# Performance work log

Hardware: AMD Instinct MI355X
Metric: run time of the kernel (lower is better)

Reference implementation:

```python
import math
import jax, jax.numpy as jnp
from jax import lax

D_MODEL = 2048
BATCH = 32
SEQ = 256
DEPTH = 4
DEC_BATCH = 2
DEC_SEQ = 1024

GRID_W = 64
N_MIXERS = 2
N_GDN = (DEPTH + 1) // 2
N_POOL = DEPTH // 2
GDN_HEADS = 16
GDN_DK = 128
GDN_DV = 128
GDN_QK = GDN_HEADS * GDN_DK
GDN_VW = GDN_HEADS * GDN_DV
GDN_PROJ = 2 * GDN_QK + 2 * GDN_VW + 4 * GDN_HEADS
CONV_K = 5
CONV_PAD = CONV_K // 2
CHUNK = 64
POOL_WINDOWS = (2, 4, 8, 16)
POOL_GROUP = D_MODEL // len(POOL_WINDOWS)
D_FF = 128 * ((8 * D_MODEL // 3 + 127) // 128)
N_MOD = 9
RMS_EPS = 1e-6
L2_EPS = 1e-6
POS_BASE = 10000.0


def rmsnorm(x, g):
    xf = x.astype(jnp.float32)
    y = xf * lax.rsqrt(jnp.mean(xf * xf, axis=-1, keepdims=True) + RMS_EPS)
    return (y * g.astype(jnp.float32)).astype(x.dtype)


def mod_norm(x, mod, s, g):
    return rmsnorm(x, g) * (1 + mod[:, :, 3 * s + 1]) + mod[:, :, 3 * s]


def grid_pos_embed(n_tok, dtype):
    rows = n_tok // GRID_W
    idx = jnp.arange(rows * GRID_W)
    r = (idx // GRID_W).astype(jnp.float32)
    col = (idx % GRID_W).astype(jnp.float32)
    n_freq = D_MODEL // 4
    freqs = jnp.exp(-math.log(POS_BASE) * jnp.arange(n_freq, dtype=jnp.float32) / n_freq)
    ar = r[:, None] * freqs
    ac = col[:, None] * freqs
    return jnp.concatenate([jnp.sin(ar), jnp.cos(ar), jnp.sin(ac), jnp.cos(ac)], axis=-1).astype(dtype)


def swiglu(h, w_in, w_out):
    gu = jnp.einsum('btd,df->btf', h, w_in)
    gate, up = jnp.split(gu, 2, axis=-1)
    return jnp.einsum('btf,fd->btd', jax.nn.silu(gate) * up, w_out)


def centred_short_conv(u, w):
    t = u.shape[1]
    up = jnp.pad(u, ((0, 0), (CONV_PAD, CONV_PAD), (0, 0)))
    acc = up[:, 0:t] * w[0]
    for j in range(1, CONV_K):
        acc = acc + up[:, j:j + t] * w[j]
    return jax.nn.silu(acc)


def l2norm(x):
    return x * lax.rsqrt(jnp.sum(x * x, axis=-1, keepdims=True) + L2_EPS)


def gated_delta_chunked(q, k, v, g, beta, s0):
    b, t, h, _ = q.shape
    dv = v.shape[-1]
    n = t // CHUNK

    def blk(a):
        a = a.reshape((b, n, CHUNK, h) + a.shape[3:])
        return jnp.moveaxis(a, 3, 1)

    q, k, v, g, beta = blk(q), blk(k), blk(v), blk(g), blk(beta)
    gam = jnp.cumsum(g, axis=-1)
    diff = gam[..., :, None] - gam[..., None, :]
    idx = jnp.arange(CHUNK)
    incl = idx[:, None] >= idx[None, :]
    strict = idx[:, None] > idx[None, :]
    dec_incl = jnp.exp(jnp.where(incl, diff, -jnp.inf))
    dec_strict = jnp.where(strict, dec_incl, 0.0)
    a_kk = beta[..., None] * jnp.einsum('bhncd,bhnsd->bhncs', k, k) * dec_strict
    rhs_w = k * (beta * jnp.exp(gam))[..., None]
    rhs_u = v * beta[..., None]
    w_mat = lax.linalg.triangular_solve(a_kk, rhs_w, left_side=True, lower=True, unit_diagonal=True)
    u_mat = lax.linalg.triangular_solve(a_kk, rhs_u, left_side=True, lower=True, unit_diagonal=True)
    a_qk = jnp.einsum('bhncd,bhnsd->bhncs', q, k) * dec_incl
    q_g = q * jnp.exp(gam)[..., None]
    k_d = k * jnp.exp(gam[..., -1:] - gam)[..., None]
    c_dec = jnp.exp(gam[..., -1])
    xs = tuple(jnp.moveaxis(a, 2, 0) for a in (w_mat, u_mat, a_qk, q_g, k_d, c_dec))

    def step(s, inp):
        w_c, u_c, aqk_c, qg_c, kd_c, dec_c = inp
        v_new = u_c - jnp.einsum('bhcd,bhde->bhce', w_c, s)
        o_c = jnp.einsum('bhcd,bhde->bhce', qg_c, s) + jnp.einsum('bhcs,bhse->bhce', aqk_c, v_new)
        s = s * dec_c[..., None, None] + jnp.einsum('bhcd,bhce->bhde', kd_c, v_new)
        return s, o_c

    s_fin, o = lax.scan(step, s0, xs)
    o = jnp.transpose(o, (1, 0, 3, 2, 4)).reshape(b, t, h, dv)
    return o, s_fin


def gdn_mixer(h, s0, w_in, conv_w, a_log, dt_bias, norm_g, w_out):
    b, t, _ = h.shape
    f32 = jnp.float32
    proj = jnp.einsum('btd,dp->btp', h, w_in)
    qkv = centred_short_conv(proj[..., :2 * GDN_QK + GDN_VW], conv_w).astype(f32)
    q = l2norm(qkv[..., :GDN_QK].reshape(b, t, GDN_HEADS, GDN_DK)) * (GDN_DK ** -0.5)
    k = l2norm(qkv[..., GDN_QK:2 * GDN_QK].reshape(b, t, GDN_HEADS, GDN_DK))
    v = qkv[..., 2 * GDN_QK:].reshape(b, t, GDN_HEADS, GDN_DV)
    z = proj[..., 2 * GDN_QK + GDN_VW:2 * GDN_QK + 2 * GDN_VW].astype(f32).reshape(b, t, GDN_HEADS, GDN_DV)
    ab = proj[..., 2 * GDN_QK + 2 * GDN_VW:].astype(f32).reshape(b, t, 2, 2, GDN_HEADS)
    g = -jnp.exp(a_log.astype(f32)) * jax.nn.softplus(ab[..., 0, :] + dt_bias.astype(f32))
    beta = jax.nn.sigmoid(ab[..., 1, :])
    s0 = s0.astype(f32)
    o_f, s_f = gated_delta_chunked(q, k, v, g[:, :, 0], beta[:, :, 0], s0[:, 0])
    fl = lambda a: jnp.flip(a, axis=1)
    o_b, s_b = gated_delta_chunked(fl(q), fl(k), fl(v), fl(g[:, :, 1]), fl(beta[:, :, 1]), s0[:, 1])
    o = o_f + fl(o_b)
    o = o * lax.rsqrt(jnp.mean(o * o, axis=-1, keepdims=True) + RMS_EPS) * norm_g.astype(f32) * jax.nn.silu(z)
    out = jnp.einsum('btv,vd->btd', o.reshape(b, t, GDN_VW).astype(h.dtype), w_out)
    return out, jnp.stack([s_f, s_b], axis=1)


def pool_mixer(h, w, scale):
    b, t, _ = h.shape
    hf = h.astype(jnp.float32)
    cs = jnp.concatenate([jnp.zeros((b, 1, D_MODEL), jnp.float32), jnp.cumsum(hf, axis=1)], axis=1)
    pos = jnp.arange(t)
    outs = []
    for gi, win in enumerate(POOL_WINDOWS):
        lo = jnp.maximum(pos - win // 2, 0)
        hi = jnp.minimum(pos + win - win // 2, t)
        sl = slice(gi * POOL_GROUP, (gi + 1) * POOL_GROUP)
        csg = cs[..., sl]
        mean = (jnp.take(csg, hi, axis=1) - jnp.take(csg, lo, axis=1)) / (hi - lo).astype(jnp.float32)[None, :, None]
        outs.append(jnp.einsum('btc,cd->btd', (mean - hf[..., sl]).astype(h.dtype), w[gi]))
    return jnp.concatenate(outs, axis=-1) * scale


def setup_inputs(seed: int = 0) -> dict:
    key = jax.random.key(seed)
    ks = jax.random.split(key, 24)
    nrm = lambda k, shape, s: jax.random.normal(k, shape, jnp.float32) * s
    dt = jnp.exp(jax.random.uniform(ks[13], (N_GDN, 2, GDN_HEADS), jnp.float32, math.log(0.001), math.log(0.1)))
    return {
        'x_prompt': nrm(ks[0], (BATCH, SEQ, D_MODEL), 1.0),
        'x_sample': nrm(ks[1], (DEC_BATCH, DEC_SEQ, D_MODEL), 1.0),
        'state_gdn': nrm(ks[2], (DEC_BATCH, N_GDN, 2, GDN_HEADS, GDN_DK, GDN_DV), 0.5),
        'c': nrm(ks[3], (DEC_BATCH, D_MODEL), 1.0),
        'c_ctx': nrm(ks[4], (D_MODEL,), 1.0),
        'w_mod': nrm(ks[5], (DEPTH, D_MODEL, N_MOD * D_MODEL), 0.5 * D_MODEL ** -0.5),
        'b_mod': nrm(ks[6], (DEPTH, N_MOD * D_MODEL), 0.01),
        'norm_g': 1.0 + nrm(ks[7], (DEPTH, 3, D_MODEL), 0.02),
        'ffn_w_in': nrm(ks[8], (DEPTH, 2, D_MODEL, 2 * D_FF), D_MODEL ** -0.5),
        'ffn_w_out': nrm(ks[9], (DEPTH, 2, D_FF, D_MODEL), D_FF ** -0.5),
        'gdn_w_in': nrm(ks[10], (N_GDN, D_MODEL, GDN_PROJ), D_MODEL ** -0.5),
        'gdn_conv': nrm(ks[11], (N_GDN, CONV_K, 2 * GDN_QK + GDN_VW), CONV_K ** -0.5),
        'gdn_a_log': jnp.log(jax.random.uniform(ks[12], (N_GDN, 2, GDN_HEADS), jnp.float32, 1.0, 16.0)),
        'gdn_dt_bias': dt + jnp.log(-jnp.expm1(-dt)),
        'gdn_norm_g': 1.0 + nrm(ks[14], (N_GDN, GDN_DV), 0.02),
        'gdn_w_out': nrm(ks[15], (N_GDN, GDN_VW, D_MODEL), GDN_VW ** -0.5),
        'pool_w': nrm(ks[16], (N_POOL, len(POOL_WINDOWS), POOL_GROUP, POOL_GROUP), POOL_GROUP ** -0.5),
        'pool_scale': 1.0 + nrm(ks[17], (N_POOL, D_MODEL), 0.02),
        'final_g': 1.0 + nrm(ks[18], (D_MODEL,), 0.02),
    }


def reference(x_prompt, x_sample, state_gdn, c, c_ctx, w_mod, b_mod, norm_g, ffn_w_in, ffn_w_out,
              gdn_w_in, gdn_conv, gdn_a_log, gdn_dt_bias, gdn_norm_g, gdn_w_out, pool_w, pool_scale, final_g):
    xp = x_prompt
    xs = x_sample + grid_pos_embed(x_sample.shape[1], x_sample.dtype)[None]
    sc = jax.nn.silu(c)
    sctx = jax.nn.silu(c_ctx)[None]
    new_states = []
    for l in range(DEPTH):
        mp = (sctx @ w_mod[l] + b_mod[l]).reshape(1, 1, N_MOD, D_MODEL)
        ms = (sc @ w_mod[l] + b_mod[l]).reshape(-1, 1, N_MOD, D_MODEL)
        xp = xp + 0.5 * mp[:, :, 2] * swiglu(mod_norm(xp, mp, 0, norm_g[l, 0]), ffn_w_in[l, 0], ffn_w_out[l, 0])
        xs = xs + 0.5 * ms[:, :, 2] * swiglu(mod_norm(xs, ms, 0, norm_g[l, 0]), ffn_w_in[l, 0], ffn_w_out[l, 0])
        hp = mod_norm(xp, mp, 1, norm_g[l, 1])
        hs = mod_norm(xs, ms, 1, norm_g[l, 1])
        mi = l // N_MIXERS
        if l % N_MIXERS == 0:
            gw = (gdn_w_in[mi], gdn_conv[mi], gdn_a_log[mi], gdn_dt_bias[mi], gdn_norm_g[mi], gdn_w_out[mi])
            s_zero = jnp.zeros((xp.shape[0], 2, GDN_HEADS, GDN_DK, GDN_DV), jnp.float32)
            op, sp = gdn_mixer(hp, s_zero, *gw)
            os_, _ = gdn_mixer(hs, state_gdn[:, mi], *gw)
            new_states.append(sp)
        else:
            op = pool_mixer(hp, pool_w[mi], pool_scale[mi])
            os_ = pool_mixer(hs, pool_w[mi], pool_scale[mi])
        xp = xp + mp[:, :, 5] * op
        xs = xs + ms[:, :, 5] * os_
        xp = xp + 0.5 * mp[:, :, 8] * swiglu(mod_norm(xp, mp, 2, norm_g[l, 2]), ffn_w_in[l, 1], ffn_w_out[l, 1])
        xs = xs + 0.5 * ms[:, :, 8] * swiglu(mod_norm(xs, ms, 2, norm_g[l, 2]), ffn_w_in[l, 1], ffn_w_out[l, 1])
    y_prompt = rmsnorm(xp, final_g)
    y_sample = rmsnorm(xs, final_g)
    new_state_gdn = jnp.stack(new_states, axis=1).astype(state_gdn.dtype)
    return (y_prompt, y_sample, new_state_gdn)
```

## Files before the change

### kernel.hip

```cpp
#include <hip/hip_runtime.h>
#include <cstdio>
#include <cstdint>

#define GAS __attribute__((address_space(1)))
#define LAS __attribute__((address_space(3)))
typedef unsigned short bf16_t;
typedef short bf16x8 __attribute__((ext_vector_type(8)));
typedef short bf16x4 __attribute__((ext_vector_type(4)));
typedef float f32x4 __attribute__((ext_vector_type(4)));
typedef float f32x2 __attribute__((ext_vector_type(2)));
typedef unsigned u32x4 __attribute__((ext_vector_type(4)));
typedef unsigned u32x2 __attribute__((ext_vector_type(2)));

constexpr int D = 2048, NCTX = 8192, NLAT = 2048, MTOK = 10240, DEPTH = 4, DFF = 5504, NGU = 11008;
constexpr int NPROJ = 8256, NPROJ_PAD = 8448, NMOD = 9, NQKV = 6144, NMODC = NMOD * D;
constexpr int SEQ = 256, DSEQ = 1024, NB = 32, NDB = 2, HEADS = 16, DKV = 128, CHUNK = 64;
constexpr float RMS_EPS = 1e-6f, L2_EPS = 1e-6f;

constexpr size_t MiB = 1u << 20;
constexpr size_t WS_CTL = 0, CTL_ZERO_BYTES = 1 * MiB;
constexpr size_t WS_MODP = 1 * MiB;
constexpr size_t WS_MODS = 8 * MiB;
constexpr size_t WS_RSTD = 9 * MiB;
constexpr size_t WS_GG = 10 * MiB;
// ... 440 lines not shown
        for (int r = lo; r < hi; ++r) sum += *(const GAS f32x4*)(X + (size_t)r * D + col) * RS[r];
        for (int t = r0; t < r0 + 16; ++t) {
            const f32x4 own = *(const GAS f32x4*)(X + (size_t)t * D + col) * RS[t];
            const float inv = 1.0f / (float)(hi - lo);
            const f32x4 o = gs * (sum * inv - own);
            u32x2 w; w.x = cvt_pk_bf16(o.x, o.y); w.y = cvt_pk_bf16(o.z, o.w);
            *(GAS u32x2*)((GAS bf16_t*)(a.ws + WS_H) + (size_t)t * D + col) = w;
            if (t + half < s1) { sum += *(const GAS f32x4*)(X + (size_t)(t + half) * D + col) * RS[t + half]; ++hi; }
            if (t - half >= s0) { sum -= *(const GAS f32x4*)(X + (size_t)(t - half) * D + col) * RS[t - half]; ++lo; }
        }
    }
}

__device__ __forceinline__ void gdn_prep_phase(const Frame& F_in, const Args& a, int mi) {
    OPAQUE_FRAME(F);
    const GAS bf16_t* P = (const GAS bf16_t*)(a.ws + WS_P); GAS bf16_t* Q = (GAS bf16_t*)(a.ws + WS_QKV);
    const int ch8 = F.tid & 15, rr = F.tid >> 4;
    for (int unit = F.vcu; unit < 160 * 16; unit += F.G) {
        const int blk = unit >> 4, h = unit & 15, r0 = blk * 64;
        const int s0 = r0 < NCTX ? (r0 & ~(SEQ - 1)) : NCTX + ((r0 - NCTX) & ~(DSEQ - 1));
        const int s1 = s0 + (r0 < NCTX ? SEQ : DSEQ);
        if (F.tid < 128) {
            const int c = F.tid & 63, dir = F.tid >> 6, tok = r0 + c;
            const GAS float* ab = (const GAS float*)(a.ws + WS_AB) + (size_t)tok * 64 + dir * 32 + h;
            const float xa = ab[0] + a.gdn_dt_bias[(mi * 2 + dir) * 16 + h], xb = ab[16];
            const float sp = (xa > 20.f) ? xa : log1pf(expf(xa));
            const float g = -expf(a.gdn_a_log[(mi * 2 + dir) * 16 + h]) * sp;
            const float be = 1.0f / (1.0f + expf(-xb));
            __hip_atomic_store((GAS float*)(a.ws + WS_GG) + ((size_t)dir * MTOK + tok) * 16 + h, g, __ATOMIC_RELAXED, __HIP_MEMORY_SCOPE_AGENT);
            __hip_atomic_store((GAS float*)(a.ws + WS_GB) + ((size_t)dir * MTOK + tok) * 16 + h, be, __ATOMIC_RELAXED, __HIP_MEMORY_SCOPE_AGENT);
        }
#pragma unroll 1
        for (int ten = 0; ten < 3; ++ten) {
            const int chan = ten * D + h * DKV + ch8 * 8;
            float w[5][8];
#pragma unroll
            for (int j = 0; j < 5; ++j) { const GAS f32x4* wp = (const GAS f32x4*)((const GAS float*)a.gdn_conv + ((size_t)mi * 5 + j) * NQKV + chan); const f32x4 w0 = wp[0], w1 = wp[1];
                w[j][0] = w0.x; w[j][1] = w0.y; w[j][2] = w0.z; w[j][3] = w0.w; w[j][4] = w1.x; w[j][5] = w1.y; w[j][6] = w1.z; w[j][7] = w1.w; }
#pragma unroll
            for (int ps = 0; ps < 2; ++ps) {
                const int tok = r0 + rr + 32 * ps;
                float acc[8] = {0.f, 0.f, 0.f, 0.f, 0.f, 0.f, 0.f, 0.f};
#pragma unroll
                for (int j = 0; j < 5; ++j) { const int t = tok + j - 2;
                    u32x4 u = {0u, 0u, 0u, 0u}; if (t >= s0 && t < s1) u = *(const GAS u32x4*)(P + (size_t)t * 8192 + chan);
                    acc[0] = fmaf(bf_lo(u.x), w[j][0], acc[0]); acc[1] = fmaf(bf_hi(u.x), w[j][1], acc[1]); acc[2] = fmaf(bf_lo(u.y), w[j][2], acc[2]); acc[3] = fmaf(bf_hi(u.y), w[j][3], acc[3]);
                    acc[4] = fmaf(bf_lo(u.z), w[j][4], acc[4]); acc[5] = fmaf(bf_hi(u.z), w[j][5], acc[5]); acc[6] = fmaf(bf_lo(u.w), w[j][6], acc[6]); acc[7] = fmaf(bf_hi(u.w), w[j][7], acc[7]); }
                float ss = 0.f;
#pragma unroll
                for (int i = 0; i < 8; ++i) { acc[i] = silu_f(acc[i]); ss += acc[i] * acc[i]; }
                if (ten < 2) {
                    ss += __shfl_xor(ss, 1); ss += __shfl_xor(ss, 2); ss += __shfl_xor(ss, 4); ss += __shfl_xor(ss, 8);
                    float sc = 1.0f / sqrtf(ss + L2_EPS); if (ten == 0) sc *= 0.08838834764831845f;
#pragma unroll
                    for (int i = 0; i < 8; ++i) acc[i] *= sc;
                }
                u32x4 o; o.x = cvt_pk_bf16(acc[0], acc[1]); o.y = cvt_pk_bf16(acc[2], acc[3]); o.z = cvt_pk_bf16(acc[4], acc[5]); o.w = cvt_pk_bf16(acc[6], acc[7]);
                *(GAS u32x4*)(Q + (size_t)tok * NQKV + chan) = o;
            }
        }
    }
}
__device__ __forceinline__ void gdn_post_phase(const Frame& F_in, const Args& a, int mi) {
    OPAQUE_FRAME(F);
    const int gw = F.vcu * NWAVES + F.wave, NGW = F.G * NWAVES;
    const GAS float* O0 = (const GAS float*)(a.ws + WS_O); const GAS float* O1 = O0 + (size_t)MTOK * D;
    for (int m = gw; m < MTOK; m += NGW) {
#pragma unroll
        for (int j = 0; j < 8; ++j) {
            const int e0 = 4 * (F.lane + 64 * j);
            const f32x4 o = *(const GAS f32x4*)(O0 + (size_t)m * D + e0) + *(const GAS f32x4*)(O1 + (size_t)m * D + e0);
            float ss = (o.x * o.x + o.y * o.y) + (o.z * o.z + o.w * o.w);
            ss += __shfl_xor(ss, 1); ss += __shfl_xor(ss, 2); ss += __shfl_xor(ss, 4); ss += __shfl_xor(ss, 8); ss += __shfl_xor(ss, 16);
            const float r = 1.0f / sqrtf(ss * (1.0f / DKV) + RMS_EPS);
            const f32x4 ng = *(const GAS f32x4*)((const GAS float*)a.gdn_norm_g + mi * DKV + (e0 & 127));
            const u32x2 zz = *(const GAS u32x2*)((const GAS bf16_t*)(a.ws + WS_P) + (size_t)m * 8192 + NQKV + e0);
            f32x4 v = o * r * ng; v.x *= silu_f(bf_lo(zz.x)); v.y *= silu_f(bf_hi(zz.x)); v.z *= silu_f(bf_lo(zz.y)); v.w *= silu_f(bf_hi(zz.y));
            u32x2 w; w.x = cvt_pk_bf16(v.x, v.y); w.y = cvt_pk_bf16(v.z, v.w);
            *(GAS u32x2*)((GAS bf16_t*)(a.ws + WS_H) + (size_t)m * D + e0) = w;
        }
    }
}

constexpr int SC_Z = 0, SC_Q = 34816, SC_K = 52224, SC_V = 69632, SC_AKK = 88064, SC_TW = 106496, SC_TU = 115712, SC_AQK = 124928, SC_WN = 134144, SC_G = 151552, SC_XS = 153600;
__device__ __forceinline__ int off256(int row, int cb) { return row * 272 + cb; }
__device__ __forceinline__ int off128(int row, int cb) { return row * 144 + cb; }
__device__ __forceinline__ bf16x8 ldf256(LAS unsigned char* base, int row0, int ks, int fr, int fq) { return *(const LAS bf16x8*)(base + off256(row0 + fr, 64 * ks + 16 * fq)); }
__device__ __forceinline__ bf16x8 ldf128(LAS unsigned char* base, int row0, int ks, int fr, int fq) { return *(const LAS bf16x8*)(base + off128(row0 + fr, 64 * ks + 16 * fq)); }
__device__ __forceinline__ bf16x8 ldtr256(LAS unsigned char* base, int n0, int ks, int fr, int fq) {
    const int q = fr >> 2, p = fr & 3, r = 32 * ks + 8 * fq + q, cb = 2 * (n0 + 4 * p);
    const bf16x4 lo = __builtin_amdgcn_ds_read_tr16_b64_v4i16((LAS bf16x4*)(base + off256(r, cb)));
    const bf16x4 hi = __builtin_amdgcn_ds_read_tr16_b64_v4i16((LAS bf16x4*)(base + off256(r + 4, cb)));
    return __builtin_shufflevector(lo, hi, 0, 1, 2, 3, 4, 5, 6, 7);
}
#define MFMA16(a, b, c) __builtin_amdgcn_mfma_f32_16x16x32_bf16(a, b, c, 0, 0, 0)

__device__ __forceinline__ void scan_item(const Frame& F, const Args& a, int mi, int islat, int b, int h, int dir) {
    LAS unsigned char* L = F.lds;
    const int w = F.wave; int lane0 = F.lane; int tid0 = F.tid; asm volatile("" : "+v"(lane0), "+v"(tid0));
    const int T = islat ? DSEQ : SEQ, t0 = islat ? NCTX + b * DSEQ : b * SEQ, nchunk = T / CHUNK;
    const GAS bf16_t* Qc = (const GAS bf16_t*)(a.ws + WS_QKV);
    GAS float* Og = (GAS float*)(a.ws + WS_O) + (size_t)dir * MTOK * D;
    const GAS float* GGp = (const GAS float*)(a.ws + WS_GG) + (size_t)dir * MTOK * 16 + h;
    const GAS float* GBp = (const GAS float*)(a.ws + WS_GB) + (size_t)dir * MTOK * 16 + h;
    f32x4 accz[8];
    { const int fr = lane0 & 15, fq = lane0 >> 4;
    if (islat) {
        const GAS float* sp = (const GAS float*)a.state_gdn + ((((size_t)b * 2 + mi) * 2 + dir) * 16 + h) * (DKV * DKV);
#pragma unroll
        for (int dkt = 0; dkt < 8; ++dkt)
#pragma unroll
            for (int r = 0; r < 4; ++r) accz[dkt][r] = sp[(size_t)(16 * dkt + 4 * fq + r) * DKV + 16 * w + fr];
    } else {
#pragma unroll
        for (int dkt = 0; dkt < 8; ++dkt) accz[dkt] = (f32x4){0.f, 0.f, 0.f, 0.f};
    }
#pragma unroll
    for (int dkt = 0; dkt < 8; ++dkt) { u32x2 z; z.x = cvt_pk_bf16(accz[dkt][0], accz[dkt][1]); z.y = cvt_pk_bf16(accz[dkt][2], accz[dkt][3]);
        *(LAS u32x2*)(L + SC_Z + off256(16 * w + fr, 2 * (16 * dkt + 4 * fq))) = z; } }
    u32x4 pq[2], pk[2], pv[2]; float pg = 0.f, pb = 0.f;
#define SCAN_PREFETCH(nn) do { _Pragma("unroll") for (int ps = 0; ps < 2; ++ps) { const int c_ = rr + 32 * ps; const int tok_ = dir ? t0 + T - 1 - (64 * (nn) + c_) : t0 + 64 * (nn) + c_; \
            const GAS bf16_t* src_ = Qc + (size_t)tok_ * NQKV + h * DKV + ch8 * 8; pq[ps] = *(const GAS u32x4*)src_; pk[ps] = *(const GAS u32x4*)(src_ + D); pv[ps] = *(const GAS u32x4*)(src_ + 2 * D); } \
        if (w == 0) { const int tok_ = dir ? t0 + T - 1 - (64 * (nn) + lane) : t0 + 64 * (nn) + lane; pg = GGp[(size_t)tok_ * 16]; pb = GBp[(size_t)tok_ * 16]; } } while (0)
    { const int lane = lane0, ch8 = tid0 & 15, rr = tid0 >> 4; SCAN_PREFETCH(0); }

    for (int n = 0; n < nchunk; ++n) {
        LAS unsigned char *bZ = L + SC_Z, *bQ = L + SC_Q, *bK = L + SC_K, *bV = L + SC_V, *bAKK = L + SC_AKK, *bAQK = L + SC_AQK, *bWN = L + SC_WN, *bXS = L + SC_XS, *bG = L + SC_G;
        int lane = lane0, tid = tid0;
        asm volatile("" : "+v"(bZ), "+v"(bQ), "+v"(bK), "+v"(bV), "+v"(bAKK), "+v"(bAQK), "+v"(bWN), "+v"(bXS), "+v"(bG), "+v"(lane), "+v"(tid));
        const int fr = lane & 15, fq = lane >> 4, ch8 = tid & 15, rr = tid >> 4;
        LAS float* gam = (LAS float*)bG; LAS float* bet = gam + 64; LAS float* eg = gam + 128; LAS float* edl = gam + 192; LAS float* fwv = gam + 256; LAS float* fuv = gam + 320;
        if (w == 0) {
            float cs = pg;
#pragma unroll
            for (int o = 1; o < 64; o <<= 1) { const float t = __shfl_up(cs, o); if (lane >= o) cs += t; }
            const float last = __shfl(cs, 63);
            const float e = fast_exp(cs);
            gam[lane] = cs; bet[lane] = pb; eg[lane] = e; edl[lane] = fast_exp(last - cs); fwv[lane] = pb * e; fuv[lane] = pb;
        }
#pragma unroll
        for (int ps = 0; ps < 2; ++ps) { const int o = off256(rr + 32 * ps, ch8 * 16);
            *(LAS u32x4*)(bQ + o) = pq[ps]; *(LAS u32x4*)(bK + o) = pk[ps]; *(LAS u32x4*)(bV + o) = pv[ps]; }
        __syncthreads();
        if (n + 1 < nchunk) SCAN_PREFETCH(n + 1);
        {
            const int tsel = w >> 2, st = w & 3;
            bf16x8 af[4];
#pragma unroll
            for (int ks = 0; ks < 4; ++ks) af[ks] = ldf256(bK, 16 * st, ks, fr, fq);
            LAS unsigned char* Bsrc = tsel ? bQ : bK;
#pragma unroll
            for (int ct = 0; ct < 4; ++ct) {
                f32x4 acc = {0.f, 0.f, 0.f, 0.f};
                if (ct >= st) {
#pragma unroll
                    for (int ks = 0; ks < 4; ++ks) acc = MFMA16(af[ks], ldf256(Bsrc, 16 * ct, ks, fr, fq), acc);
                }
                const int c = 16 * ct + fr, s0 = 16 * st + 4 * fq;
                const float gc = gam[c], bc = bet[c];
                f32x4 o;
#pragma unroll
                for (int r = 0; r < 4; ++r) { const int s = s0 + r; const float e = fast_exp(gc - gam[s]);
                    o[r] = tsel ? ((c >= s) ? acc[r] * e : 0.f) : ((c > s) ? bc * acc[r] * e : 0.f); }
                if (tsel) { u32x2 wv; wv.x = cvt_pk_bf16(o[0], o[1]); wv.y = cvt_pk_bf16(o[2], o[3]); *(LAS u32x2*)(bAQK + off128(c, 2 * s0)) = wv; }
                else *(LAS f32x4*)(bAKK + c * 256 + s0 * 4) = o;
            }
        }
        __syncthreads();
        if (w == 0) {
            const int g = fq, j = fr;
            {
                LAS unsigned char* bb = bAKK + g * (16 * 256 + 64);
                float t[16]; t[0] = 0.f;
#define D1_BATCH(c_lo, c_hi) { f32x4 rv[16][4]; float aj[16]; \
                    _Pragma("unroll") for (int c = c_lo; c < c_hi; ++c) { aj[c] = *(const LAS float*)(bb + c * 256 + j * 4); \
                        _Pragma("unroll") for (int q = 0; q < 4; ++q) if (4 * q < c) rv[c][q] = *(const LAS f32x4*)(bb + c * 256 + q * 16); } \
                    _Pragma("unroll") for (int c = c_lo; c < c_hi; ++c) { float a0 = -aj[c], a1 = 0.f; \
                        _Pragma("unroll") for (int s = 0; s < c; ++s) { if (s & 1) a1 = fmaf(-rv[c][s >> 2][s & 3], t[s], a1); else a0 = fmaf(-rv[c][s >> 2][s & 3], t[s], a0); } \
                        t[c] = a0 + a1; } \
                    asm volatile("" : "+v"(t[c_hi - 1])); }
                D1_BATCH(1, 6) D1_BATCH(6, 11) D1_BATCH(11, 16)
#undef D1_BATCH
#pragma unroll
                for (int c = 0; c < 16; ++c) *(LAS float*)(bb + c * 256 + j * 4) = t[c];
                *(LAS float*)(bb + j * 256 + j * 4) = 1.0f;
            }
#define TA(r_, c_) (*(const LAS float*)(bAKK + (r_) * 256 + (c_) * 4))
#define XSA(r_, c_) (*(LAS float*)(bXS + (r_) * 128 + (c_) * 4))
#define MF32(a_, b_, c_) __builtin_amdgcn_mfma_f32_16x16x4f32(a_, b_, c_, 0, 0, 0)
            {
                f32x4 x0 = {0.f, 0.f, 0.f, 0.f}, x1 = x0;
#pragma unroll
                for (int kk = 0; kk < 4; ++kk) { x0 = MF32(TA(16 + j, 4 * kk + g), TA(4 * kk + g, j), x0); x1 = MF32(TA(48 + j, 32 + 4 * kk + g), TA(32 + 4 * kk + g, 32 + j), x1); }
#pragma unroll
                for (int r = 0; r < 4; ++r) { XSA(4 * g + r, j) = x0[r]; XSA(16 + 4 * g + r, j) = x1[r]; }
                f32x4 y0 = {0.f, 0.f, 0.f, 0.f}, y1 = y0;
#pragma unroll
                for (int kk = 0; kk < 4; ++kk) { y0 = MF32(TA(16 + j, 16 + 4 * kk + g), XSA(4 * kk + g, j), y0); y1 = MF32(TA(48 + j, 48 + 4 * kk + g), XSA(16 + 4 * kk + g, j), y1); }
#pragma unroll
                for (int r = 0; r < 4; ++r) { *(LAS float*)(bAKK + (16 + 4 * g + r) * 256 + j * 4) = -y0[r]; *(LAS float*)(bAKK + (48 + 4 * g + r) * 256 + (32 + j) * 4) = -y1[r]; }
            }
            {
                f32x4 y[2][2];
#pragma unroll
                for (int rt = 0; rt < 2; ++rt)
#pragma unroll
                    for (int ct = 0; ct < 2; ++ct) { y[rt][ct] = (f32x4){0.f, 0.f, 0.f, 0.f};
#pragma unroll
                        for (int kk = 4 * ct; kk < 8; ++kk) y[rt][ct] = MF32(TA(32 + 16 * rt + j, 4 * kk + g), TA(4 * kk + g, 16 * ct + j), y[rt][ct]); }
#pragma unroll
                for (int rt = 0; rt < 2; ++rt)
#pragma unroll
                    for (int ct = 0; ct < 2; ++ct)
#pragma unroll
                        for (int r = 0; r < 4; ++r) XSA(16 * rt + 4 * g + r, 16 * ct + j) = y[rt][ct][r];
                f32x4 z[2][2];
#pragma unroll
                for (int rt = 0; rt < 2; ++rt)
#pragma unroll
                    for (int ct = 0; ct < 2; ++ct) { z[rt][ct] = (f32x4){0.f, 0.f, 0.f, 0.f};
#pragma unroll
                        for (int kk = 0; kk < 4 * (rt + 1); ++kk) z[rt][ct] = MF32(TA(32 + 16 * rt + j, 32 + 4 * kk + g), XSA(4 * kk + g, 16 * ct + j), z[rt][ct]); }
#pragma unroll
                for (int rt = 0; rt < 2; ++rt)
#pragma unroll
                    for (int ct = 0; ct < 2; ++ct)
#pragma unroll
                        for (int r = 0; r < 4; ++r) *(LAS float*)(bAKK + (32 + 16 * rt + 4 * g + r) * 256 + (16 * ct + j) * 4) = -z[rt][ct][r];
            }
#undef TA
#undef XSA
#undef MF32
        }
        __syncthreads();
        f32x4 accu[4];
        {
            bf16x8 kt[2], vt[2];
#pragma unroll
            for (int ks = 0; ks < 2; ++ks) { kt[ks] = ldtr256(bK, 16 * w, ks, fr, fq); vt[ks] = ldtr256(bV, 16 * w, ks, fr, fq); }
#pragma unroll
            for (int ct = 0; ct < 4; ++ct) {
                f32x4 aw = {0.f, 0.f, 0.f, 0.f}; accu[ct] = (f32x4){0.f, 0.f, 0.f, 0.f};
#pragma unroll
                for (int ks = 0; ks < 2; ++ks) {
                    const LAS f32x4* tp = (const LAS f32x4*)(bAKK + (16 * ct + fr) * 256 + (32 * ks + 8 * fq) * 4);
                    const f32x4 t0v = tp[0], t1v = tp[1];
                    const LAS f32x4* fwp = (const LAS f32x4*)(fwv + 32 * ks + 8 * fq); const LAS f32x4* fup = (const LAS f32x4*)(fuv + 32 * ks + 8 * fq);
                    const f32x4 w0 = t0v * fwp[0], w1 = t1v * fwp[1], u0 = t0v * fup[0], u1 = t1v * fup[1];
                    u32x4 tw, tu; tw.x = cvt_pk_bf16(w0[0], w0[1]); tw.y = cvt_pk_bf16(w0[2], w0[3]); tw.z = cvt_pk_bf16(w1[0], w1[1]); tw.w = cvt_pk_bf16(w1[2], w1[3]);
                    tu.x = cvt_pk_bf16(u0[0], u0[1]); tu.y = cvt_pk_bf16(u0[2], u0[3]); tu.z = cvt_pk_bf16(u1[0], u1[1]); tu.w = cvt_pk_bf16(u1[2], u1[3]);
                    aw = MFMA16(kt[ks], __builtin_bit_cast(bf16x8, tw), aw); accu[ct] = MFMA16(__builtin_bit_cast(bf16x8, tu), vt[ks], accu[ct]);
                }
                u32x2 wv; wv.x = cvt_pk_bf16(-aw[0], -aw[1]); wv.y = cvt_pk_bf16(-aw[2], -aw[3]);
                *(LAS u32x2*)(bWN + off256(16 * ct + fr, 2 * (16 * w + 4 * fq))) = wv;
            }
        }
        __syncthreads();
        {
            bf16x8 zf[4];
#pragma unroll
            for (int ks = 0; ks < 4; ++ks) zf[ks] = ldf256(bZ, 16 * w, ks, fr, fq);
#pragma unroll
            for (int ct = 0; ct < 4; ++ct) {
#pragma unroll
                for (int ks = 0; ks < 4; ++ks) accu[ct] = MFMA16(ldf256(bWN, 16 * ct, ks, fr, fq), zf[ks], accu[ct]);
                const int c0 = 16 * ct + 4 * fq, dv = 16 * w + fr;
                const f32x4 ed = *(const LAS f32x4*)(edl + c0);
                u32x2 v1, v2; v1.x = cvt_pk_bf16(accu[ct][0], accu[ct][1]); v1.y = cvt_pk_bf16(accu[ct][2], accu[ct][3]);
                v2.x = cvt_pk_bf16(accu[ct][0] * ed[0], accu[ct][1] * ed[1]); v2.y = cvt_pk_bf16(accu[ct][2] * ed[2], accu[ct][3] * ed[3]);
                *(LAS u32x2*)(bV + off128(dv, 2 * c0)) = v1; *(LAS u32x2*)(bAKK + off128(dv, 2 * c0)) = v2;
            }
            bf16x8 vf[2], vd[2];
#pragma unroll
            for (int ks = 0; ks < 2; ++ks) { vf[ks] = ldf128(bV, 16 * w, ks, fr, fq); vd[ks] = ldf128(bAKK, 16 * w, ks, fr, fq); }
#pragma unroll
            for (int ct = 0; ct < 4; ++ct) {
                f32x4 ao = {0.f, 0.f, 0.f, 0.f};
#pragma unroll
                for (int ks = 0; ks < 4; ++ks) ao = MFMA16(zf[ks], ldf256(bQ, 16 * ct, ks, fr, fq), ao);
                const int c = 16 * ct + fr; ao = ao * eg[c];
#pragma unroll
                for (int ks = 0; ks < 2; ++ks) ao = MFMA16(vf[ks], ldf128(bAQK, 16 * ct, ks, fr, fq), ao);
                const int tok = dir ? t0 + T - 1 - (64 * n + c) : t0 + 64 * n + c;
                *(GAS f32x4*)(Og + (size_t)tok * D + h * DKV + 16 * w + 4 * fq) = ao;
            }
            const float cdec = eg[63];
#pragma unroll
            for (int dkt = 0; dkt < 8; ++dkt) {
                accz[dkt] = accz[dkt] * cdec;
#pragma unroll
                for (int ks = 0; ks < 2; ++ks) accz[dkt] = MFMA16(ldtr256(bK, 16 * dkt, ks, fr, fq), vd[ks], accz[dkt]);
                u32x2 z; z.x = cvt_pk_bf16(accz[dkt][0], accz[dkt][1]); z.y = cvt_pk_bf16(accz[dkt][2], accz[dkt][3]);
                *(LAS u32x2*)(bZ + off256(16 * w + fr, 2 * (16 * dkt + 4 * fq))) = z;
            }
        }
        __syncthreads();
    }
#undef SCAN_PREFETCH
    if (!islat) {
        const int fr = lane0 & 15, fq = lane0 >> 4;
        GAS float* sp = (GAS float*)a.out + (size_t)MTOK * D + ((((size_t)b * 2 + mi) * 2 + dir) * 16 + h) * (DKV * DKV);
#pragma unroll
        for (int dkt = 0; dkt < 8; ++dkt)
#pragma unroll
            for (int r = 0; r < 4; ++r) sp[(size_t)(16 * dkt + 4 * fq + r) * DKV + 16 * w + fr] = accz[dkt][r];
    }
}
__device__ __forceinline__ void gdn_scan_phase(const Frame& F, const Args& a, int mi) {
    const int c = F.vcu;
    const int nit = (F.G == 256) ? (c < 64 ? 2 : 5) : (64 + 1024 - c + F.G - 1) / F.G;
    for (int j = 0; j < nit; ++j) {
        int i;
        if (F.G == 256) i = (c < 64) ? (j == 0 ? c : 64 + c) : 64 + 64 + (c - 64) * 5 + j; else i = c + j * F.G;
        const int islat = i < 64; const int q = islat ? i : i - 64;
        scan_item(F, a, mi, islat, q >> 5, (q >> 1) & 15, q & 1);
    }
}

__global__ void __launch_bounds__(NWAVES * 64, 2) fwd_kernel(Args a) {
    extern __shared__ __attribute__((aligned(16))) unsigned char lds_raw[];
    Frame F;
    F.lds = (LAS unsigned char*)lds_raw;
    F.tid = threadIdx.x; F.lane = F.tid & 63; F.wave = __builtin_amdgcn_readfirstlane(F.tid >> 6);
    F.G = gridDim.x; { const int bx = blockIdx.x; F.vcu = (F.G % 8 == 0) ? (bx % 8) * (F.G / 8) + bx / 8 : bx; }
    volatile LAS unsigned* MISC = (volatile LAS unsigned*)(F.lds + MISC_OFF);
    for (int u = F.tid; u < (LDS_BYTES - MISC_OFF) / 4; u += NWAVES * 64) MISC[u] = 0u;
    __syncthreads();
    unsigned char* ws = a.ws;
    XcdBarrier bar = xcd_barrier_post((unsigned*)(ws + WS_CTL) + 4096, MISC + 8);
#define GRID_BAR() xcd_barrier(bar)
    const float* mods = (const float*)(ws + WS_MODS);

    prologue_a(F, a);
    GRID_BAR();
    prologue_b(F, a);
    GRID_BAR();

    for (int l = 0; l < DEPTH; ++l) {
        const float* modl = mods + (size_t)l * 3 * NMODC;
        const int mi = l >> 1;
        norm_phase(F, a, a.norm_g + (size_t)(l * 3 + 0) * D, modl, 0);
        GRID_BAR();
        { pg8::Gemm g{(const bf16_t*)(ws + WS_H), (const bf16_t*)(ws + WS_BT1 + (size_t)(l * 2 + 0) * SZ_BT1), D, D, D};
          pg8::StaticOrder S; S.init(MTOK / 256, NGU / 256, F.G, (int)blockIdx.x, 0);
          pg8::EpiSwiGLU E{(bf16_t*)(ws + WS_ACT)};
          pg8::gemm_phase<pg8::EpiSwiGLU>(F.lds, g, S, E); }
        GRID_BAR();
        { pg8::Gemm g{(const bf16_t*)(ws + WS_ACT), (const bf16_t*)(ws + WS_BT2 + (size_t)(l * 2 + 0) * SZ_BT2), DFF, DFF, DFF};
          pg8::StaticOrder S; S.init(MTOK / 256, D / 256, F.G, (int)blockIdx.x, 0);
          pg8::EpiResid E{(float*)(ws + WS_X), modl + 2 * D, nullptr, 0.5f};
          pg8::gemm_phase<pg8::EpiResid>(F.lds, g, S, E); }
        GRID_BAR();
        if ((l & 1) == 0) {
            norm_phase(F, a, a.norm_g + (size_t)(l * 3 + 1) * D, modl, 1);
            GRID_BAR();
            { pg8::Gemm g{(const bf16_t*)(ws + WS_H), (const bf16_t*)(ws + WS_BTG + (size_t)mi * SZ_BTG), D, D, D};
              pg8::StaticOrder S; S.init(MTOK / 256, NPROJ_PAD / 256, F.G, (int)blockIdx.x, 0);
              pg8::EpiProj E{(bf16_t*)(ws + WS_P), (float*)(ws + WS_AB)};
              pg8::gemm_phase<pg8::EpiProj>(F.lds, g, S, E); }
            GRID_BAR();
            gdn_prep_phase(F, a, mi);
            GRID_BAR();
            gdn_scan_phase(F, a, mi);
            GRID_BAR();
            gdn_post_phase(F, a, mi);
            GRID_BAR();
            { pg8::Gemm g{(const bf16_t*)(ws + WS_H), (const bf16_t*)(ws + WS_BTO + (size_t)mi * SZ_BTO), D, D, D};
              pg8::StaticOrder S; S.init(MTOK / 256, D / 256, F.G, (int)blockIdx.x, 0);
              pg8::EpiResid E{(float*)(ws + WS_X), modl + 5 * D, nullptr, 1.0f};
              pg8::gemm_phase<pg8::EpiResid>(F.lds, g, S, E); }
            GRID_BAR();
        } else {
            rstd_phase(F, a);
            GRID_BAR();
            pool_pre_phase(F, a, a.norm_g + (size_t)(l * 3 + 1) * D, modl);
            GRID_BAR();
            { pg8::Gemm g{(const bf16_t*)(ws + WS_H), (const bf16_t*)(ws + WS_BTP + (size_t)mi * SZ_BTP), D, 512, 512};
              pg8::StaticOrder S; S.init(MTOK / 256, D / 256, F.G, (int)blockIdx.x, 1);
              pg8::EpiResid E{(float*)(ws + WS_X), modl + 5 * D, a.pool_scale + (size_t)mi * D, 1.0f};
              pg8::gemm_phase<pg8::EpiResid>(F.lds, g, S, E); }
            GRID_BAR();
// ... 39 lines not shown
```

Baseline: 7.738 ms.

## Use LDS-only barriers and batch LDS fragment loads in the DeltaNet chunk scan

Measured after the change: 7.634 ms. No clear change (-1.3%).

```diff
diff --git a/kernel.hip b/kernel.hip
--- a/kernel.hip
+++ b/kernel.hip
@@ -546,7 +546,7 @@
     }
 }
 
-constexpr int SC_Z = 0, SC_Q = 34816, SC_K = 52224, SC_V = 69632, SC_AKK = 88064, SC_TW = 106496, SC_TU = 115712, SC_AQK = 124928, SC_WN = 134144, SC_G = 151552, SC_XS = 153600;
+constexpr int SC_Z = 0, SC_Q = 34816, SC_K = 52224, SC_V = 69632, SC_AKK = 88064, SC_TW = 106496, SC_TU = 115712, SC_AQK = 124928, SC_WN = 134144, SC_G = 151552, SC_XS = 153600, TKS = 272;
 __device__ __forceinline__ int off256(int row, int cb) { return row * 272 + cb; }
 __device__ __forceinline__ int off128(int row, int cb) { return row * 144 + cb; }
 __device__ __forceinline__ bf16x8 ldf256(LAS unsigned char* base, int row0, int ks, int fr, int fq) { return *(const LAS bf16x8*)(base + off256(row0 + fr, 64 * ks + 16 * fq)); }
@@ -561,6 +561,7 @@
 
 __device__ __forceinline__ void scan_item(const Frame& F, const Args& a, int mi, int islat, int b, int h, int dir) {
     LAS unsigned char* L = F.lds;
+#define SCAN_BAR() do { asm volatile("s_waitcnt lgkmcnt(0)" ::: "memory"); __builtin_amdgcn_s_barrier(); asm volatile("" ::: "memory"); } while (0)
     const int w = F.wave; int lane0 = F.lane; int tid0 = F.tid; asm volatile("" : "+v"(lane0), "+v"(tid0));
     const int T = islat ? DSEQ : SEQ, t0 = islat ? NCTX + b * DSEQ : b * SEQ, nchunk = T / CHUNK;
     const GAS bf16_t* Qc = (const GAS bf16_t*)(a.ws + WS_QKV);
@@ -605,40 +606,48 @@
 #pragma unroll
         for (int ps = 0; ps < 2; ++ps) { const int o = off256(rr + 32 * ps, ch8 * 16);
             *(LAS u32x4*)(bQ + o) = pq[ps]; *(LAS u32x4*)(bK + o) = pk[ps]; *(LAS u32x4*)(bV + o) = pv[ps]; }
-        __syncthreads();
+        SCAN_BAR();
         if (n + 1 < nchunk) SCAN_PREFETCH(n + 1);
         {
             const int tsel = w >> 2, st = w & 3;
-            bf16x8 af[4];
+            LAS unsigned char* Bsrc = tsel ? bQ : bK;
+            bf16x8 af[4], bfr[4][4];
 #pragma unroll
             for (int ks = 0; ks < 4; ++ks) af[ks] = ldf256(bK, 16 * st, ks, fr, fq);
-            LAS unsigned char* Bsrc = tsel ? bQ : bK;
+#pragma unroll
+            for (int ct = 0; ct < 4; ++ct)
+#pragma unroll
+                for (int ks = 0; ks < 4; ++ks) bfr[ct][ks] = ldf256(Bsrc, 16 * ct, ks, fr, fq);
+            const int s0 = 16 * st + 4 * fq;
+            const f32x4 gs4 = *(const LAS f32x4*)(gam + s0);
+            float gc[4], bc[4];
+#pragma unroll
+            for (int ct = 0; ct < 4; ++ct) { gc[ct] = gam[16 * ct + fr]; bc[ct] = bet[16 * ct + fr]; }
+            f32x4 acc[4];
+#pragma unroll
+            for (int ct = 0; ct < 4; ++ct) { acc[ct] = (f32x4){0.f, 0.f, 0.f, 0.f};
+#pragma unroll
+                for (int ks = 0; ks < 4; ++ks) acc[ct] = MFMA16(af[ks], bfr[ct][ks], acc[ct]); }
 #pragma unroll
             for (int ct = 0; ct < 4; ++ct) {
-                f32x4 acc = {0.f, 0.f, 0.f, 0.f};
-                if (ct >= st) {
-#pragma unroll
-                    for (int ks = 0; ks < 4; ++ks) acc = MFMA16(af[ks], ldf256(Bsrc, 16 * ct, ks, fr, fq), acc);
-                }
-                const int c = 16 * ct + fr, s0 = 16 * st + 4 * fq;
-                const float gc = gam[c], bc = bet[c];
+                const int c = 16 * ct + fr;
                 f32x4 o;
 #pragma unroll
-                for (int r = 0; r < 4; ++r) { const int s = s0 + r; const float e = fast_exp(gc - gam[s]);
-                    o[r] = tsel ? ((c >= s) ? acc[r] * e : 0.f) : ((c > s) ? bc * acc[r] * e : 0.f); }
+                for (int r = 0; r < 4; ++r) { const int s = s0 + r; const float e = fast_exp(gc[ct] - gs4[r]);
+                    const float vq = (c >= s) ? acc[ct][r] * e : 0.f, vk = (c > s) ? bc[ct] * acc[ct][r] * e : 0.f; o[r] = tsel ? vq : vk; }
                 if (tsel) { u32x2 wv; wv.x = cvt_pk_bf16(o[0], o[1]); wv.y = cvt_pk_bf16(o[2], o[3]); *(LAS u32x2*)(bAQK + off128(c, 2 * s0)) = wv; }
-                else *(LAS f32x4*)(bAKK + c * 256 + s0 * 4) = o;
-            }
-        }
-        __syncthreads();
+                else *(LAS f32x4*)(bAKK + c * TKS + s0 * 4) = o;
+            }
+        }
+        SCAN_BAR();
         if (w == 0) {
             const int g = fq, j = fr;
             {
-                LAS unsigned char* bb = bAKK + g * (16 * 256 + 64);
+                LAS unsigned char* bb = bAKK + g * (16 * TKS + 64);
                 float t[16]; t[0] = 0.f;
 #define D1_BATCH(c_lo, c_hi) { f32x4 rv[16][4]; float aj[16]; \
-                    _Pragma("unroll") for (int c = c_lo; c < c_hi; ++c) { aj[c] = *(const LAS float*)(bb + c * 256 + j * 4); \
-                        _Pragma("unroll") for (int q = 0; q < 4; ++q) if (4 * q < c) rv[c][q] = *(const LAS f32x4*)(bb + c * 256 + q * 16); } \
+                    _Pragma("unroll") for (int c = c_lo; c < c_hi; ++c) { aj[c] = *(const LAS float*)(bb + c * TKS + j * 4); \
+                        _Pragma("unroll") for (int q = 0; q < 4; ++q) if (4 * q < c) rv[c][q] = *(const LAS f32x4*)(bb + c * TKS + q * 16); } \
                     _Pragma("unroll") for (int c = c_lo; c < c_hi; ++c) { float a0 = -aj[c], a1 = 0.f; \
                         _Pragma("unroll") for (int s = 0; s < c; ++s) { if (s & 1) a1 = fmaf(-rv[c][s >> 2][s & 3], t[s], a1); else a0 = fmaf(-rv[c][s >> 2][s & 3], t[s], a0); } \
                         t[c] = a0 + a1; } \
@@ -646,10 +655,10 @@
                 D1_BATCH(1, 6) D1_BATCH(6, 11) D1_BATCH(11, 16)
 #undef D1_BATCH
 #pragma unroll
-                for (int c = 0; c < 16; ++c) *(LAS float*)(bb + c * 256 + j * 4) = t[c];
-                *(LAS float*)(bb + j * 256 + j * 4) = 1.0f;
-            }
-#define TA(r_, c_) (*(const LAS float*)(bAKK + (r_) * 256 + (c_) * 4))
+                for (int c = 0; c < 16; ++c) *(LAS float*)(bb + c * TKS + j * 4) = t[c];
+                *(LAS float*)(bb + j * TKS + j * 4) = 1.0f;
+            }
+#define TA(r_, c_) (*(const LAS float*)(bAKK + (r_) * TKS + (c_) * 4))
 #define XSA(r_, c_) (*(LAS float*)(bXS + (r_) * 128 + (c_) * 4))
 #define MF32(a_, b_, c_) __builtin_amdgcn_mfma_f32_16x16x4f32(a_, b_, c_, 0, 0, 0)
             {
@@ -662,7 +671,7 @@
 #pragma unroll
                 for (int kk = 0; kk < 4; ++kk) { y0 = MF32(TA(16 + j, 16 + 4 * kk + g), XSA(4 * kk + g, j), y0); y1 = MF32(TA(48 + j, 48 + 4 * kk + g), XSA(16 + 4 * kk + g, j), y1); }
 #pragma unroll
-                for (int r = 0; r < 4; ++r) { *(LAS float*)(bAKK + (16 + 4 * g + r) * 256 + j * 4) = -y0[r]; *(LAS float*)(bAKK + (48 + 4 * g + r) * 256 + (32 + j) * 4) = -y1[r]; }
+                for (int r = 0; r < 4; ++r) { *(LAS float*)(bAKK + (16 + 4 * g + r) * TKS + j * 4) = -y0[r]; *(LAS float*)(bAKK + (48 + 4 * g + r) * TKS + (32 + j) * 4) = -y1[r]; }
             }
             {
                 f32x4 y[2][2];
@@ -690,77 +699,113 @@
 #pragma unroll
                     for (int ct = 0; ct < 2; ++ct)
 #pragma unroll
-                        for (int r = 0; r < 4; ++r) *(LAS float*)(bAKK + (32 + 16 * rt + 4 * g + r) * 256 + (16 * ct + j) * 4) = -z[rt][ct][r];
+                        for (int r = 0; r < 4; ++r) *(LAS float*)(bAKK + (32 + 16 * rt + 4 * g + r) * TKS + (16 * ct + j) * 4) = -z[rt][ct][r];
             }
 #undef TA
 #undef XSA
 #undef MF32
         }
-        __syncthreads();
+        SCAN_BAR();
         f32x4 accu[4];
         {
-            bf16x8 kt[2], vt[2];
-#pragma unroll
-            for (int ks = 0; ks < 2; ++ks) { kt[ks] = ldtr256(bK, 16 * w, ks, fr, fq); vt[ks] = ldtr256(bV, 16 * w, ks, fr, fq); }
+            bf16x8 kt[2], vt[2]; f32x4 tv[4][2][2], fw4[2][2], fu4[2][2];
+#pragma unroll
+            for (int ks = 0; ks < 2; ++ks) { kt[ks] = ldtr256(bK, 16 * w, ks, fr, fq); vt[ks] = ldtr256(bV, 16 * w, ks, fr, fq);
+#pragma unroll
+                for (int hh = 0; hh < 2; ++hh) { fw4[ks][hh] = *(const LAS f32x4*)(fwv + 32 * ks + 8 * fq + 4 * hh); fu4[ks][hh] = *(const LAS f32x4*)(fuv + 32 * ks + 8 * fq + 4 * hh); } }
+#pragma unroll
+            for (int ct = 0; ct < 4; ++ct)
+#pragma unroll
+                for (int ks = 0; ks < 2; ++ks) { const LAS f32x4* tp = (const LAS f32x4*)(bAKK + (16 * ct + fr) * TKS + (32 * ks + 8 * fq) * 4); tv[ct][ks][0] = tp[0]; tv[ct][ks][1] = tp[1]; }
+            f32x4 aw[4];
 #pragma unroll
             for (int ct = 0; ct < 4; ++ct) {
-                f32x4 aw = {0.f, 0.f, 0.f, 0.f}; accu[ct] = (f32x4){0.f, 0.f, 0.f, 0.f};
+                aw[ct] = (f32x4){0.f, 0.f, 0.f, 0.f}; accu[ct] = (f32x4){0.f, 0.f, 0.f, 0.f};
 #pragma unroll
                 for (int ks = 0; ks < 2; ++ks) {
-                    const LAS f32x4* tp = (const LAS f32x4*)(bAKK + (16 * ct + fr) * 256 + (32 * ks + 8 * fq) * 4);
-                    const f32x4 t0v = tp[0], t1v = tp[1];
-                    const LAS f32x4* fwp = (const LAS f32x4*)(fwv + 32 * ks + 8 * fq); const LAS f32x4* fup = (const LAS f32x4*)(fuv + 32 * ks + 8 * fq);
-                    const f32x4 w0 = t0v * fwp[0], w1 = t1v * fwp[1], u0 = t0v * fup[0], u1 = t1v * fup[1];
+                    const f32x4 w0 = tv[ct][ks][0] * fw4[ks][0], w1 = tv[ct][ks][1] * fw4[ks][1], u0 = tv[ct][ks][0] * fu4[ks][0], u1 = tv[ct][ks][1] * fu4[ks][1];
                     u32x4 tw, tu; tw.x = cvt_pk_bf16(w0[0], w0[1]); tw.y = cvt_pk_bf16(w0[2], w0[3]); tw.z = cvt_pk_bf16(w1[0], w1[1]); tw.w = cvt_pk_bf16(w1[2], w1[3]);
                     tu.x = cvt_pk_bf16(u0[0], u0[1]); tu.y = cvt_pk_bf16(u0[2], u0[3]); tu.z = cvt_pk_bf16(u1[0], u1[1]); tu.w = cvt_pk_bf16(u1[2], u1[3]);
-                    aw = MFMA16(kt[ks], __builtin_bit_cast(bf16x8, tw), aw); accu[ct] = MFMA16(__builtin_bit_cast(bf16x8, tu), vt[ks], accu[ct]);
+                    aw[ct] = MFMA16(kt[ks], __builtin_bit_cast(bf16x8, tw), aw[ct]); accu[ct] = MFMA16(__builtin_bit_cast(bf16x8, tu), vt[ks], accu[ct]);
                 }
-                u32x2 wv; wv.x = cvt_pk_bf16(-aw[0], -aw[1]); wv.y = cvt_pk_bf16(-aw[2], -aw[3]);
-                *(LAS u32x2*)(bWN + off256(16 * ct + fr, 2 * (16 * w + 4 * fq))) = wv;
-            }
-        }
-        __syncthreads();
+            }
+#pragma unroll
+            for (int ct = 0; ct < 4; ++ct) { u32x2 wv; wv.x = cvt_pk_bf16(-aw[ct][0], -aw[ct][1]); wv.y = cvt_pk_bf16(-aw[ct][2], -aw[ct][3]);
+                *(LAS u32x2*)(bWN + off256(16 * ct + fr, 2 * (16 * w + 4 * fq))) = wv; }
+        }
+        SCAN_BAR();
         {
             bf16x8 zf[4];
-#pragma unroll
-            for (int ks = 0; ks < 4; ++ks) zf[ks] = ldf256(bZ, 16 * w, ks, fr, fq);
-#pragma unroll
-            for (int ct = 0; ct < 4; ++ct) {
-#pragma unroll
-                for (int ks = 0; ks < 4; ++ks) accu[ct] = MFMA16(ldf256(bWN, 16 * ct, ks, fr, fq), zf[ks], accu[ct]);
-                const int c0 = 16 * ct + 4 * fq, dv = 16 * w + fr;
-                const f32x4 ed = *(const LAS f32x4*)(edl + c0);
-                u32x2 v1, v2; v1.x = cvt_pk_bf16(accu[ct][0], accu[ct][1]); v1.y = cvt_pk_bf16(accu[ct][2], accu[ct][3]);
-                v2.x = cvt_pk_bf16(accu[ct][0] * ed[0], accu[ct][1] * ed[1]); v2.y = cvt_pk_bf16(accu[ct][2] * ed[2], accu[ct][3] * ed[3]);
-                *(LAS u32x2*)(bV + off128(dv, 2 * c0)) = v1; *(LAS u32x2*)(bAKK + off128(dv, 2 * c0)) = v2;
-            }
-            bf16x8 vf[2], vd[2];
-#pragma unroll
-            for (int ks = 0; ks < 2; ++ks) { vf[ks] = ldf128(bV, 16 * w, ks, fr, fq); vd[ks] = ldf128(bAKK, 16 * w, ks, fr, fq); }
-#pragma unroll
-            for (int ct = 0; ct < 4; ++ct) {
-                f32x4 ao = {0.f, 0.f, 0.f, 0.f};
-#pragma unroll
-                for (int ks = 0; ks < 4; ++ks) ao = MFMA16(zf[ks], ldf256(bQ, 16 * ct, ks, fr, fq), ao);
-                const int c = 16 * ct + fr; ao = ao * eg[c];
-#pragma unroll
-                for (int ks = 0; ks < 2; ++ks) ao = MFMA16(vf[ks], ldf128(bAQK, 16 * ct, ks, fr, fq), ao);
-                const int tok = dir ? t0 + T - 1 - (64 * n + c) : t0 + 64 * n + c;
-                *(GAS f32x4*)(Og + (size_t)tok * D + h * DKV + 16 * w + 4 * fq) = ao;
-            }
-            const float cdec = eg[63];
-#pragma unroll
-            for (int dkt = 0; dkt < 8; ++dkt) {
-                accz[dkt] = accz[dkt] * cdec;
-#pragma unroll
-                for (int ks = 0; ks < 2; ++ks) accz[dkt] = MFMA16(ldtr256(bK, 16 * dkt, ks, fr, fq), vd[ks], accz[dkt]);
-                u32x2 z; z.x = cvt_pk_bf16(accz[dkt][0], accz[dkt][1]); z.y = cvt_pk_bf16(accz[dkt][2], accz[dkt][3]);
-                *(LAS u32x2*)(bZ + off256(16 * w + fr, 2 * (16 * dkt + 4 * fq))) = z;
-            }
-        }
-        __syncthreads();
+            {
+                bf16x8 wf[4][4]; f32x4 ed[4];
+#pragma unroll
+                for (int ks = 0; ks < 4; ++ks) zf[ks] = ldf256(bZ, 16 * w, ks, fr, fq);
+#pragma unroll
+                for (int ct = 0; ct < 4; ++ct) { ed[ct] = *(const LAS f32x4*)(edl + 16 * ct + 4 * fq);
+#pragma unroll
+                    for (int ks = 0; ks < 4; ++ks) wf[ct][ks] = ldf256(bWN, 16 * ct, ks, fr, fq); }
+#pragma unroll
+                for (int ct = 0; ct < 4; ++ct)
+#pragma unroll
+                    for (int ks = 0; ks < 4; ++ks) accu[ct] = MFMA16(wf[ct][ks], zf[ks], accu[ct]);
+#pragma unroll
+                for (int ct = 0; ct < 4; ++ct) {
+                    const int c0 = 16 * ct + 4 * fq, dv = 16 * w + fr;
+                    u32x2 v1, v2; v1.x = cvt_pk_bf16(accu[ct][0], accu[ct][1]); v1.y = cvt_pk_bf16(accu[ct][2], accu[ct][3]);
+                    v2.x = cvt_pk_bf16(accu[ct][0] * ed[ct][0], accu[ct][1] * ed[ct][1]); v2.y = cvt_pk_bf16(accu[ct][2] * ed[ct][2], accu[ct][3] * ed[ct][3]);
+                    *(LAS u32x2*)(bV + off128(dv, 2 * c0)) = v1; *(LAS u32x2*)(bAKK + off128(dv, 2 * c0)) = v2;
+                }
+            }
+            f32x4 ao[4];
+            {
+                bf16x8 qf[4][4]; float egc[4];
+#pragma unroll
+                for (int ct = 0; ct < 4; ++ct) { egc[ct] = eg[16 * ct + fr];
+#pragma unroll
+                    for (int ks = 0; ks < 4; ++ks) qf[ct][ks] = ldf256(bQ, 16 * ct, ks, fr, fq); }
+#pragma unroll
+                for (int ct = 0; ct < 4; ++ct) { ao[ct] = (f32x4){0.f, 0.f, 0.f, 0.f};
+#pragma unroll
+                    for (int ks = 0; ks < 4; ++ks) ao[ct] = MFMA16(zf[ks], qf[ct][ks], ao[ct]);
+                    ao[ct] = ao[ct] * egc[ct]; }
+            }
+            bf16x8 vd[2];
+            {
+                bf16x8 vf[2], aq[4][2];
+#pragma unroll
+                for (int ks = 0; ks < 2; ++ks) { vf[ks] = ldf128(bV, 16 * w, ks, fr, fq); vd[ks] = ldf128(bAKK, 16 * w, ks, fr, fq);
+#pragma unroll
+                    for (int ct = 0; ct < 4; ++ct) aq[ct][ks] = ldf128(bAQK, 16 * ct, ks, fr, fq); }
+#pragma unroll
+                for (int ct = 0; ct < 4; ++ct) {
+#pragma unroll
+                    for (int ks = 0; ks < 2; ++ks) ao[ct] = MFMA16(vf[ks], aq[ct][ks], ao[ct]);
+                    const int c = 16 * ct + fr; const int tok = dir ? t0 + T - 1 - (64 * n + c) : t0 + 64 * n + c;
+                    *(GAS f32x4*)(Og + (size_t)tok * D + h * DKV + 16 * w + 4 * fq) = ao[ct];
+                }
+            }
+            {
+                const float cdec = eg[63];
+                bf16x8 ktr[8][2];
+#pragma unroll
+                for (int dkt = 0; dkt < 8; ++dkt)
+#pragma unroll
+                    for (int ks = 0; ks < 2; ++ks) ktr[dkt][ks] = ldtr256(bK, 16 * dkt, ks, fr, fq);
+#pragma unroll
+                for (int dkt = 0; dkt < 8; ++dkt) {
+                    accz[dkt] = accz[dkt] * cdec;
+#pragma unroll
+                    for (int ks = 0; ks < 2; ++ks) accz[dkt] = MFMA16(ktr[dkt][ks], vd[ks], accz[dkt]);
+                }
+#pragma unroll
+                for (int dkt = 0; dkt < 8; ++dkt) { u32x2 z; z.x = cvt_pk_bf16(accz[dkt][0], accz[dkt][1]); z.y = cvt_pk_bf16(accz[dkt][2], accz[dkt][3]);
+                    *(LAS u32x2*)(bZ + off256(16 * w + fr, 2 * (16 * dkt + 4 * fq))) = z; }
+            }
+        }
+        SCAN_BAR();
     }
 #undef SCAN_PREFETCH
+#undef SCAN_BAR
     if (!islat) {
         const int fr = lane0 & 15, fq = lane0 >> 4;
         GAS float* sp = (GAS float*)a.out + (size_t)MTOK * D + ((((size_t)b * 2 + mi) * 2 + dir) * 16 + h) * (DKV * DKV);
```
